# Kernel optimization log

Measured on AMD Instinct MI355X. Metric: run time of the kernel, lower is better.

Reference implementation:

```python
"""Hybrid decoder layer: parallel DSA-style indexer-selected sparse attention and
FoX-style forgetting attention over the same RMS-normalised input, merged by
per-channel sigmoid gates (Griffin-style) and one output projection, then a
SwiGLU FFN and a gated per-layer input embedding, then a final RMSNorm.

Inputs:  x (BATCH, SEQ, D_MODEL) f32, p (DEPTH, BATCH, SEQ, 256) f32,
         positions (BATCH, SEQ) int32, per-layer parameters stacked on DEPTH.
Output:  (BATCH, SEQ, D_MODEL).
"""
import jax
import jax.numpy as jnp
from jax import lax
import numpy as np

D_MODEL = 2048
BATCH = 2
SEQ = 4096
DEPTH = 1

HEAD_DIM = 128
HA = 8
HA_KV = 2
H_IDX = 16
D_IDX = 64
TOPK_MAX = 256
HB = 8
ROPE_THETA = 500000.0
ROT_A = HEAD_DIM // 4
ROT_IDX = D_IDX // 4
Q_BLOCK = 128
D_FF = -(-8 * D_MODEL // (3 * 256)) * 256
D_PLE = 256
EPS = 1e-6
NEG_INF = float('-inf')

SPLIT_SIZES = (
    HA * HEAD_DIM,
    HA_KV * HEAD_DIM,
    HA_KV * HEAD_DIM,
    H_IDX * D_IDX,
    D_IDX,
    H_IDX,
    HB * HEAD_DIM,
    HB * HEAD_DIM,
    HB * HEAD_DIM,
    HB,
    D_MODEL,
    D_MODEL,
)
N_IN = sum(SPLIT_SIZES)


def rmsnorm(x, g):
    xf = x.astype(jnp.float32)
    xf = xf * lax.rsqrt(jnp.mean(xf * xf, axis=-1, keepdims=True) + EPS)
    return (xf * g.astype(jnp.float32)).astype(x.dtype)


def partial_rope(x, pos, rot):
    half = rot // 2
    inv_freq = ROPE_THETA ** (-jnp.arange(half, dtype=jnp.float32) / half)
    ang = pos.astype(jnp.float32)[:, :, None] * inv_freq
    cos = jnp.cos(ang)[:, :, None, :]
    sin = jnp.sin(ang)[:, :, None, :]
    x1 = x[..., :half].astype(jnp.float32)
    x2 = x[..., half:rot].astype(jnp.float32)
    rotated = jnp.concatenate([x1 * cos - x2 * sin, x2 * cos + x1 * sin], axis=-1).astype(x.dtype)
    return jnp.concatenate([rotated, x[..., rot:]], axis=-1)


def to_blocks(a):
    b, t = a.shape[:2]
    return jnp.moveaxis(a.reshape(b, t // Q_BLOCK, Q_BLOCK, *a.shape[2:]), 1, 0)


def from_blocks(a):
    a = jnp.moveaxis(a, 0, 1)
    return a.reshape(a.shape[0], a.shape[1] * a.shape[2], *a.shape[3:])


def dsa_sparse_attention(q, k, v, q_idx, k_idx, w_idx, top_k):
    t_len = q.shape[1]
    group = HA // HA_KV
    scale = HEAD_DIM ** -0.5
    key_pos = jnp.arange(t_len)
    t_blocks = key_pos.reshape(t_len // Q_BLOCK, Q_BLOCK)
    gather = jax.vmap(lambda table, idx: table[idx])

    def block(args):
        qb, qib, wib, tb = args
        nb = qb.shape[0]
        dots = jnp.einsum('bqhd,bsd->bqhs', qib, k_idx).astype(jnp.float32)
        score = jnp.einsum('bqh,bqhs->bqs', wib.astype(jnp.float32), jax.nn.relu(dots))
        causal = key_pos[None, :] <= tb[:, None]
        score = jnp.where(causal[None], score, NEG_INF)
        _, sel = lax.top_k(score, top_k)
        valid = sel <= tb[None, :, None]
        k_sel = gather(k, sel)
        v_sel = gather(v, sel)
        qg = qb.reshape(nb, Q_BLOCK, HA_KV, group, HEAD_DIM)
        logits = jnp.einsum('bqngd,bqsnd->bqngs', qg, k_sel).astype(jnp.float32) * scale
        logits = jnp.where(valid[:, :, None, None, :], logits, NEG_INF)
        prob = jax.nn.softmax(logits, axis=-1).astype(v.dtype)
        out = jnp.einsum('bqngs,bqsnd->bqngd', prob, v_sel)
        return out.reshape(nb, Q_BLOCK, HA * HEAD_DIM)

    out = lax.map(block, (to_blocks(q), to_blocks(q_idx), to_blocks(w_idx), t_blocks))
    return from_blocks(out)


def forgetting_attention(q, k, v, log_fcum):
    t_len = q.shape[1]
    scale = HEAD_DIM ** -0.5
    key_pos = jnp.arange(t_len)
    t_blocks = key_pos.reshape(t_len // Q_BLOCK, Q_BLOCK)
    c_keys = jnp.swapaxes(log_fcum, 1, 2)

    def block(args):
        qb, cb, tb = args
        nb = qb.shape[0]
        logits = jnp.einsum('bqhd,bshd->bhqs', qb, k).astype(jnp.float32) * scale
        logits = logits + jnp.swapaxes(cb, 1, 2)[..., None] - c_keys[:, :, None, :]
        causal = key_pos[None, :] <= tb[:, None]
        logits = jnp.where(causal[None, None], logits, NEG_INF)
        prob = jax.nn.softmax(logits, axis=-1).astype(v.dtype)
        out = jnp.einsum('bhqs,bshd->bqhd', prob, v)
        return out.reshape(nb, Q_BLOCK, HB * HEAD_DIM)

    out = lax.map(block, (to_blocks(q), to_blocks(log_fcum), t_blocks))
    return from_blocks(out)


def setup_inputs(seed: int = 0) -> dict:
    key = jax.random.key(seed)
    ks = jax.random.split(key, 17)
    f32 = jnp.float32

    def normal(k, shape, fan_in):
        return jax.random.normal(k, shape, f32) * fan_in ** -0.5

    def gain(k, shape):
        return 1.0 + 0.05 * jax.random.normal(k, shape, f32)

    wa = HA * HEAD_DIM
    wb = HB * HEAD_DIM
    return {
        'x': jax.random.normal(ks[0], (BATCH, SEQ, D_MODEL), f32),
        'p': jax.random.normal(ks[1], (DEPTH, BATCH, SEQ, D_PLE), f32),
        'positions': jnp.broadcast_to(jnp.arange(SEQ, dtype=jnp.int32), (BATCH, SEQ)),
        'g_mix': gain(ks[2], (DEPTH, D_MODEL)),
        'w_in': normal(ks[3], (DEPTH, D_MODEL, N_IN), D_MODEL),
        'b_f': 1.0 + 0.5 * jax.random.normal(ks[4], (DEPTH, HB), f32),
        'w_o_a': normal(ks[5], (DEPTH, wa, D_MODEL), wa),
        'w_o_b': normal(ks[6], (DEPTH, wb, D_MODEL), wb),
        'w_out': normal(ks[7], (DEPTH, D_MODEL, D_MODEL), D_MODEL),
        'g_ffn': gain(ks[8], (DEPTH, D_MODEL)),
        'w_ffn_gate': normal(ks[9], (DEPTH, D_MODEL, D_FF), D_MODEL),
        'w_ffn_up': normal(ks[10], (DEPTH, D_MODEL, D_FF), D_MODEL),
        'w_ffn_down': normal(ks[11], (DEPTH, D_FF, D_MODEL), D_FF),
        'g_ple': gain(ks[12], (DEPTH, D_MODEL)),
        'w_ple_gate': normal(ks[13], (DEPTH, D_MODEL, D_MODEL), D_MODEL),
        'w_ple_proj': normal(ks[14], (DEPTH, D_PLE, D_MODEL), D_PLE),
        'g_final': gain(ks[15], (D_MODEL,)),
    }


def reference(x, p, positions, g_mix, w_in, b_f, w_o_a, w_o_b, w_out, g_ffn,
              w_ffn_gate, w_ffn_up, w_ffn_down, g_ple, w_ple_gate, w_ple_proj, g_final):
    b, t_len, _ = x.shape
    top_k = min(TOPK_MAX, t_len // 4)
    split_at = [int(s) for s in np.cumsum(SPLIT_SIZES)[:-1]]
    for i in range(DEPTH):
        h = rmsnorm(x, g_mix[i])
        proj = h @ w_in[i]
        (q_a, k_a, v_a, q_i, k_i, w_i, q_b, k_b, v_b, f_b, gate_a, gate_b) = jnp.split(proj, split_at, axis=-1)

        q_a = partial_rope(q_a.reshape(b, t_len, HA, HEAD_DIM), positions, ROT_A)
        k_a = partial_rope(k_a.reshape(b, t_len, HA_KV, HEAD_DIM), positions, ROT_A)
        v_a = v_a.reshape(b, t_len, HA_KV, HEAD_DIM)
        q_i = partial_rope(q_i.reshape(b, t_len, H_IDX, D_IDX), positions, ROT_IDX)
        k_i = partial_rope(k_i[:, :, None, :], positions, ROT_IDX)[:, :, 0, :]
        w_i = w_i * (H_IDX ** -0.5 * D_IDX ** -0.5)
        out_a = dsa_sparse_attention(q_a, k_a, v_a, q_i, k_i, w_i, top_k)

        log_f = jax.nn.log_sigmoid(f_b.astype(jnp.float32) + b_f[i].astype(jnp.float32))
        log_fcum = jnp.cumsum(log_f, axis=1)
        out_b = forgetting_attention(q_b.reshape(b, t_len, HB, HEAD_DIM),
                                     k_b.reshape(b, t_len, HB, HEAD_DIM),
                                     v_b.reshape(b, t_len, HB, HEAD_DIM), log_fcum)

        y_a = out_a @ w_o_a[i]
        y_b = out_b @ w_o_b[i]
        mixed = jax.nn.sigmoid(gate_a) * y_a + jax.nn.sigmoid(gate_b) * y_b
        x = x + mixed @ w_out[i]

        h = rmsnorm(x, g_ffn[i])
        x = x + (jax.nn.silu(h @ w_ffn_gate[i]) * (h @ w_ffn_up[i])) @ w_ffn_down[i]

        h = rmsnorm(x, g_ple[i])
        x = x + jax.nn.sigmoid(h @ w_ple_gate[i]) * (p[i] @ w_ple_proj[i])
    return rmsnorm(x, g_final)
```

## Files before the change

### kernel.hip

```cpp
#include <hip/hip_runtime.h>
#include <hip/hip_cooperative_groups.h>
#include <stdint.h>
#include <cstdio>

#define LAS __attribute__((address_space(3)))
typedef _Float16 h16;
typedef _Float16 h16x8 __attribute__((ext_vector_type(8)));
typedef _Float16 h16x4 __attribute__((ext_vector_type(4)));
typedef _Float16 h16x2 __attribute__((ext_vector_type(2)));
typedef float f32x4 __attribute__((ext_vector_type(4)));
typedef float f32x2 __attribute__((ext_vector_type(2)));
typedef unsigned u32x4 __attribute__((ext_vector_type(4)));
typedef unsigned u32x2 __attribute__((ext_vector_type(2)));
typedef unsigned long long u64;
__device__ __forceinline__ int lane_id() { int r; asm volatile("v_mbcnt_lo_u32_b32 %0, -1, 0\n\tv_mbcnt_hi_u32_b32 %0, -1, %0" : "=v"(r)); return r; }

constexpr int NBATCH = 2, T = 4096, MTOK = NBATCH * T, DM = 2048;
constexpr int HA = 8, HAKV = 2, HIDX = 16, DIDX = 64, HB = 8, HD = 128;
constexpr int N_IN = 9816, N_INP = 9984, DFF = 5632, DPLE = 256, TOPK = 256;
constexpr float EPS = 1e-6f;
constexpr float ATT_SCALE = 0.08838834764831845f;

constexpr size_t MiB = 1u << 20;
constexpr size_t WS_CTL = 0;
// ... 128 lines not shown

__device__ __forceinline__ void st4h(h16* p, f32x4 v) { h16x4 o; o[0] = (h16)v[0]; o[1] = (h16)v[1]; o[2] = (h16)v[2]; o[3] = (h16)v[3]; *(h16x4*)p = o; }
__device__ __forceinline__ f32x4 ld4h(const h16* p) { const h16x4 o = *(const h16x4*)p; return (f32x4){(float)o[0], (float)o[1], (float)o[2], (float)o[3]}; }
__device__ __forceinline__ float sigmoidf_(float x) { return __builtin_amdgcn_rcpf(1.0f + __expf(-x)); }
__device__ __forceinline__ float logsigmoidf_(float z) { return fminf(z, 0.f) - __logf(1.0f + __expf(-fabsf(z))); }
__device__ __forceinline__ float wave_sum(float v) {
#pragma unroll
    for (int o = 1; o < 64; o <<= 1) v += __shfl_xor(v, o);
    return v;
}

struct EpiInProj {
    unsigned char* ws; const float* b_f;
    __device__ __forceinline__ void operator()(const Acc& acc, const Unit& u, int wr, int wc, int fr, int fq) const {
        const int pn = u.pn, row0 = u.pm * 256 + wr * 64 + fr;
        const float* ROPE = (const float*)(ws + WS_ROPE);
#pragma unroll
        for (int ai = 0; ai < 2; ++ai)
#pragma unroll
            for (int m = 0; m < 4; ++m) {
                const int row = row0 + ai * 128 + m * 16, b = row >> 12, t = row & 4095;
                const float* rp = ROPE + (size_t)row * 48;
#pragma unroll
                for (int bj = 0; bj < 2; ++bj) {
                    f32x4 v0 = acc[ai][bj][m][0], v1 = acc[ai][bj][m][1];
                    const int d0 = 32 * wc + 4 * fq;
                    if (pn < 6) {
                        size_t off;
                        if (pn < 4) off = WS_QA + (((size_t)(b * HA + pn * 2 + bj) * T + t) * HD) * 2;
                        else off = (pn == 4 ? WS_KA : WS_VA) + (((size_t)(b * HAKV + bj) * T + t) * HD) * 2;
                        h16* dst = (h16*)(ws + off);
                        if (pn < 5 && wc == 0) {
                            const f32x4 c = *(const f32x4*)(rp + 4 * fq), s = *(const f32x4*)(rp + 16 + 4 * fq);
                            const f32x4 y0 = v0 * c - v1 * s, y1 = v1 * c + v0 * s; v0 = y0; v1 = y1;
                        }
                        st4h(dst + d0, v0); st4h(dst + d0 + 16, v1);
                    } else if (pn < 11) {
                        const bool is_q = pn < 10;
                        if (is_q || bj == 0) {
                            if (is_q || wc < 2) {
                                const int dd = 32 * (wc & 1) + 4 * fq;
                                const size_t off = is_q ? WS_QI + ((size_t)row * 1024 + ((pn - 6) * 4 + 2 * bj + (wc >> 1)) * 64) * 2 : WS_KI + ((size_t)row * 64) * 2;
                                h16* dst = (h16*)(ws + off);
                                if ((wc & 1) == 0) {
                                    f32x4 pr;
#pragma unroll
                                    for (int j = 0; j < 4; ++j) pr[j] = __shfl_xor(v0[j], 32);
                                    const f32x4 c = *(const f32x4*)(rp + 32 + 4 * (fq & 1)), s = *(const f32x4*)(rp + 40 + 4 * (fq & 1));
                                    v0 = (fq < 2) ? (v0 * c - pr * s) : (v0 * c + pr * s);
                                }
                                st4h(dst + dd, v0); st4h(dst + dd + 16, v1);
                            } else if (wc == 2) {
                                *(f32x4*)((float*)(ws + WS_WI) + (size_t)row * 16 + 4 * fq) = v0 * 0.03125f;
                                if (fq < 2) { const f32x4 bf = *(const f32x4*)(b_f + 4 * fq); f32x4 o;
#pragma unroll
                                    for (int j = 0; j < 4; ++j) o[j] = logsigmoidf_(v1[j] + bf[j]);
                                    *(f32x4*)((float*)(ws + WS_LOGF) + (size_t)row * 8 + 4 * fq) = o; }
                            }
                        }
                    } else if (pn < 23) {
                        const int q = pn - 11, which = q >> 2, head = (q & 3) * 2 + bj;
                        h16* dst = (h16*)(ws + WS_QB + (size_t)which * (WS_KB - WS_QB)) + ((size_t)(b * HB + head) * T + t) * HD;
                        st4h(dst + d0, v0); st4h(dst + d0 + 16, v1);
                    } else {
                        const int q = pn - 23; const int col = (q & 7) * 256 + 128 * bj + d0;
                        h16* base = (h16*)(ws + WS_SIGA + (size_t)(q >> 3) * (WS_SIGB - WS_SIGA));
#pragma unroll
                        for (int j = 0; j < 4; ++j) { v0[j] = sigmoidf_(v0[j]); v1[j] = sigmoidf_(v1[j]); }
                        st4h(base + (size_t)row * DM + col, v0); st4h(base + (size_t)row * DM + col + 16, v1);
                    }
                }
            }
    }
};
static_assert(WS_VB - WS_KB == WS_KB - WS_QB, "QB/KB/VB equally spaced");
template <bool FIRST> struct EpiGate {
    const h16* SIG; h16* MIXED;
    __device__ __forceinline__ void operator()(const Acc& acc, const Unit& u, int wr, int wc, int fr, int fq) const {
        const int row0 = u.pm * 256 + wr * 64 + fr, col0 = u.pn * 256 + 32 * wc + 4 * fq;
#pragma unroll
        for (int ai = 0; ai < 2; ++ai)
#pragma unroll
            for (int m = 0; m < 4; ++m)
#pragma unroll
                for (int bj = 0; bj < 2; ++bj)
#pragma unroll
                    for (int n = 0; n < 2; ++n) { const size_t off = (size_t)(row0 + ai * 128 + m * 16) * DM + col0 + bj * 128 + n * 16;
                        f32x4 v = ld4h(SIG + off) * acc[ai][bj][m][n]; if (!FIRST) v += ld4h(MIXED + off); st4h(MIXED + off, v); }
    }
};
__device__ __forceinline__ float sumsq4(f32x4 v) { return (v[0] * v[0] + v[1] * v[1]) + (v[2] * v[2] + v[3] * v[3]); }
struct EpiResidNorm {
    const float* BASE; float* OUT; h16* XH; float* RS;
    __device__ __forceinline__ void operator()(const Acc& acc, const Unit& u, int wr, int wc, int fr, int fq) const {
        const int row0 = u.pm * 256 + wr * 64 + fr, col0 = u.pn * 256 + 32 * wc + 4 * fq;
#pragma unroll
        for (int ai = 0; ai < 2; ++ai)
#pragma unroll
            for (int m = 0; m < 4; ++m) { const int row = row0 + ai * 128 + m * 16; float ss = 0.f;
#pragma unroll
                for (int bj = 0; bj < 2; ++bj)
#pragma unroll
                    for (int n = 0; n < 2; ++n) { const size_t off = (size_t)row * DM + col0 + bj * 128 + n * 16;
                        const f32x4 v = *(const f32x4*)(BASE + off) + acc[ai][bj][m][n]; *(f32x4*)(OUT + off) = v; st4h(XH + off, v); ss += sumsq4(v); }
                ss += __shfl_xor(ss, 16); ss += __shfl_xor(ss, 32);
                if (fq == 0) atomicAdd(RS + row, ss); }
    }
};
struct EpiSwiGLU {
    h16* ACT; const float* RS;
    __device__ __forceinline__ void operator()(const Acc& acc, const Unit& u, int wr, int wc, int fr, int fq) const {
        const int row0 = u.pm * 256 + wr * 64 + fr;
#pragma unroll
        for (int ai = 0; ai < 2; ++ai)
#pragma unroll
            for (int m = 0; m < 4; ++m) { const int row = row0 + ai * 128 + m * 16; const float r = __builtin_amdgcn_rsqf(RS[row] * (1.0f / DM) + EPS);
#pragma unroll
                for (int bj = 0; bj < 2; ++bj) { const f32x4 g = acc[ai][bj][m][0] * r, uu = acc[ai][bj][m][1] * r; f32x4 o;
#pragma unroll
                    for (int j = 0; j < 4; ++j) o[j] = g[j] * sigmoidf_(g[j]) * uu[j];
                    st4h(ACT + (size_t)row * DFF + 16 * (u.pn * 8 + bj * 4 + wc) + 4 * fq, o); } }
    }
};
struct EpiStoreH {
    h16* O; int ldc;
    __device__ __forceinline__ void operator()(const Acc& acc, const Unit& u, int wr, int wc, int fr, int fq) const {
        const int row0 = u.pm * 256 + wr * 64 + fr, col0 = u.pn * 256 + 32 * wc + 4 * fq;
#pragma unroll
        for (int ai = 0; ai < 2; ++ai)
#pragma unroll
            for (int m = 0; m < 4; ++m)
#pragma unroll
                for (int bj = 0; bj < 2; ++bj)
#pragma unroll
                    for (int n = 0; n < 2; ++n) st4h(O + (size_t)(row0 + ai * 128 + m * 16) * ldc + col0 + bj * 128 + n * 16, acc[ai][bj][m][n]);
    }
};
struct EpiPLE {
    const h16* PP; float* X; const float* RSIN; float* RSOUT;
    __device__ __forceinline__ void operator()(const Acc& acc, const Unit& u, int wr, int wc, int fr, int fq) const {
        const int row0 = u.pm * 256 + wr * 64 + fr, col0 = u.pn * 256 + 32 * wc + 4 * fq;
#pragma unroll
        for (int ai = 0; ai < 2; ++ai)
#pragma unroll
            for (int m = 0; m < 4; ++m) { const int row = row0 + ai * 128 + m * 16; const float r = __builtin_amdgcn_rsqf(RSIN[row] * (1.0f / DM) + EPS); float ss = 0.f;
#pragma unroll
                for (int bj = 0; bj < 2; ++bj)
#pragma unroll
                    for (int n = 0; n < 2; ++n) { const size_t off = (size_t)row * DM + col0 + bj * 128 + n * 16;
                        const f32x4 a = acc[ai][bj][m][n] * r, pp = ld4h(PP + off); f32x4 x = *(const f32x4*)(X + off);
#pragma unroll
                        for (int j = 0; j < 4; ++j) x[j] += sigmoidf_(a[j]) * pp[j];
                        *(f32x4*)(X + off) = x; ss += sumsq4(x); }
                ss += __shfl_xor(ss, 16); ss += __shfl_xor(ss, 32);
                if (fq == 0) atomicAdd(RSOUT + row, ss); }
    }
};

__device__ __forceinline__ int map_in(int p) {
    if (p < 2560) return p;
    if (p < 2816) { const int c = p - 2560; if (c < 64) return 2560 + c; if (c < 80) return 2624 + (c - 64); if (c < 88) return 5712 + (c - 80); return -1; }
    const int q = p - 2816; if (q < 3072) return 2640 + q; return 5720 + (q - 3072);
}
template <int MODE>
__device__ __forceinline__ const float* tr_src(const float* W0, const float* W1, int Nsrc, int n) {
    if (MODE == 0) return n < Nsrc ? W0 + n : nullptr;
    if (MODE == 1) { const int c = map_in(n); return c >= 0 ? W0 + c : nullptr; }
    return (((n >> 4) & 1) ? W1 : W0) + 16 * (n >> 5) + (n & 15);
}
template <int MODE>
__device__ __forceinline__ void ph_transpose(const float* W0, const float* W1, const float* gk, int K, int Nsrc, h16* WT, int Nphys, LAS float* scr, int gw, int NGW, int lane) {
    const int nblk = Nphys / 32, nitems = (K / 64) * nblk;
    const int lr = lane >> 3, lc = (lane & 7) * 4;
    f32x4 cur[8], nxt[8];
    int item = gw;
    if (item < nitems) { const int kb = item / nblk, nb = item % nblk; const float* src = tr_src<MODE>(W0, W1, Nsrc, 32 * nb + lc);
#pragma unroll
        for (int i = 0; i < 8; ++i) cur[i] = src ? *(const f32x4*)(src + (size_t)(64 * kb + lr + 8 * i) * Nsrc) : (f32x4){0.f, 0.f, 0.f, 0.f}; }
    for (; item < nitems; item += NGW) {
        const int kb = item / nblk, nb = item % nblk, k0 = 64 * kb, n0 = 32 * nb;
        const int itn = item + NGW;
        if (itn < nitems) { const int kbn = itn / nblk, nbn = itn % nblk; const float* src = tr_src<MODE>(W0, W1, Nsrc, 32 * nbn + lc);
#pragma unroll
            for (int i = 0; i < 8; ++i) nxt[i] = src ? *(const f32x4*)(src + (size_t)(64 * kbn + lr + 8 * i) * Nsrc) : (f32x4){0.f, 0.f, 0.f, 0.f}; }
#pragma unroll
        for (int i = 0; i < 8; ++i) { LAS float* d = scr + (lr + 8 * i) * 33 + lc; const float gg = gk ? gk[k0 + lr + 8 * i] : 1.0f; d[0] = cur[i][0] * gg; d[1] = cur[i][1] * gg; d[2] = cur[i][2] * gg; d[3] = cur[i][3] * gg; }
        __builtin_amdgcn_wave_barrier(); asm volatile("s_waitcnt lgkmcnt(0)" ::: "memory");
        const int c = lane & 7;
#pragma unroll
        for (int j = 0; j < 4; ++j) { const int nn = (lane >> 3) + 8 * j; const LAS float* sp = scr + (8 * c) * 33 + nn;
            h16x8 o;
#pragma unroll
            for (int e = 0; e < 8; ++e) o[e] = (h16)sp[e * 33];
            *(h16x8*)(WT + (size_t)(n0 + nn) * K + k0 + 8 * c) = o; }
        __builtin_amdgcn_wave_barrier(); asm volatile("s_waitcnt lgkmcnt(0)" ::: "memory");
#pragma unroll
        for (int i = 0; i < 8; ++i) cur[i] = nxt[i];
    }
}
__device__ __forceinline__ void sincos_f32arg(float ang, float& sn, float& cs) {
    const double a = (double)ang;
    const double rev = a * 0.15915494309189535;
    const double fr = rev - __builtin_rint(rev);
    const double q4 = fr * 4.0; const double qi = __builtin_rint(q4); const int qq = ((int)qi) & 3;
    const double r = (q4 - qi) * 1.5707963267948966;
    const double r2 = r * r;
    const double s = r * (1.0 + r2 * (-1.0 / 6 + r2 * (1.0 / 120 + r2 * (-1.0 / 5040 + r2 * (1.0 / 362880 + r2 * (-1.0 / 39916800))))));
    const double c = 1.0 + r2 * (-0.5 + r2 * (1.0 / 24 + r2 * (-1.0 / 720 + r2 * (1.0 / 40320 + r2 * (-1.0 / 3628800 + r2 * (1.0 / 479001600))))));
    double so, co;
    if (qq == 0) { so = s; co = c; } else if (qq == 1) { so = c; co = -s; } else if (qq == 2) { so = -s; co = -c; } else { so = -c; co = s; }
    sn = (float)so; cs = (float)co;
}
__device__ __forceinline__ void ph_rope(const int* pos, float* ROPE, int gtid, int NGT) {
    for (int idx = gtid; idx < MTOK * 24; idx += NGT) {
        const int tok = idx / 24, i = idx % 24, k = i < 16 ? i : 2 * (i - 16);
        float f = 0x1.000000p+0f;
        f = k == 1 ? 0x1.c2ef76p-2f : f; f = k == 2 ? 0x1.8d275ep-3f : f; f = k == 3 ? 0x1.5dc95ap-4f : f; f = k == 4 ? 0x1.341190p-5f : f; f = k == 5 ? 0x1.0f5384p-6f : f;
        f = k == 6 ? 0x1.ddee9cp-8f : f; f = k == 7 ? 0x1.a4ee3ep-9f : f; f = k == 8 ? 0x1.72ba44p-10f : f; f = k == 9 ? 0x1.468318p-11f : f; f = k == 10 ? 0x1.1f91f0p-12f : f;
        f = k == 11 ? 0x1.fa8b84p-14f : f; f = k == 12 ? 0x1.be218ap-15f : f; f = k == 13 ? 0x1.88ec22p-16f : f; f = k == 14 ? 0x1.5a0f50p-17f : f; f = k == 15 ? 0x1.30c94ep-18f : f;
        const float ang = (float)pos[tok] * f;
        float sn, cs; sincos_f32arg(ang, sn, cs);
        float* rp = ROPE + (size_t)tok * 48;
        if (i < 16) { rp[i] = cs; rp[16 + i] = sn; } else { rp[32 + (i - 16)] = cs; rp[40 + (i - 16)] = sn; }
    }
}
template <bool TO_F32>
__device__ __forceinline__ void ph_rmsnorm(const float* X, const float* g, h16* OUTH, float* OUTF, int gw, int NGW, int lane) {
    for (int row = gw; row < MTOK; row += NGW) {
        const f32x4* xr = (const f32x4*)(X + (size_t)row * DM) + lane;
        f32x4 v[8]; float s = 0.f;
#pragma unroll
        for (int j = 0; j < 8; ++j) { v[j] = xr[64 * j]; s += (v[j][0] * v[j][0] + v[j][1] * v[j][1]) + (v[j][2] * v[j][2] + v[j][3] * v[j][3]); }
        const float r = 1.0f / sqrtf(wave_sum(s) * (1.0f / DM) + EPS);
#pragma unroll
        for (int j = 0; j < 8; ++j) { const f32x4 gg = *((const f32x4*)g + lane + 64 * j); const f32x4 o = v[j] * r * gg;
            if (TO_F32) *((f32x4*)(OUTF + (size_t)row * DM) + lane + 64 * j) = o; else st4h(OUTH + (size_t)row * DM + 4 * (lane + 64 * j), o); }
    }
}
__device__ __forceinline__ void ph_final(float* X, const float* g, const float* RS, int gw, int NGW, int lane) {
    for (int row = gw; row < MTOK; row += NGW) {
        f32x4* xr = (f32x4*)(X + (size_t)row * DM) + lane; const float r = __builtin_amdgcn_rsqf(RS[row] * (1.0f / DM) + EPS);
        f32x4 v[8];
#pragma unroll
        for (int j = 0; j < 8; ++j) v[j] = xr[64 * j];
#pragma unroll
        for (int j = 0; j < 8; ++j) xr[64 * j] = v[j] * r * *((const f32x4*)g + lane + 64 * j);
    }
}
__device__ __forceinline__ void ph_cumsum(const float* LOGF, float* CBS, int bh, int lane) {
    const int b = bh >> 3, h = bh & 7;
    float v[64];
#pragma unroll
    for (int it = 0; it < 64; ++it) v[it] = LOGF[(size_t)(b * T + it * 64 + lane) * 8 + h];
    float run = 0.f;
#pragma unroll
    for (int it = 0; it < 64; ++it) {
        float x = v[it];
#pragma unroll
        for (int o = 1; o < 64; o <<= 1) { const float nb = __shfl_up(x, o); if (lane >= o) x += nb; }
        CBS[(size_t)bh * T + it * 64 + lane] = (run + x) * -11.313708498984761f;
        run += __shfl(x, 63);
    }
}

__device__ __forceinline__ unsigned fkey(float f) { const unsigned u = __float_as_uint(f + 0.0f); return (u & 0x80000000u) ? ~u : (u | 0x80000000u); }
__device__ __forceinline__ unsigned count_ge(const unsigned (&key)[64], unsigned th, int nj) {
    unsigned c = 0;
#pragma unroll
    for (int j8 = 0; j8 < 8; ++j8) {
        if (8 * j8 < nj) {
#pragma unroll
            for (int j = 8 * j8; j < 8 * j8 + 8; ++j) c += (key[j] >= th) ? 1u : 0u;
        }
    }
#pragma unroll
    for (int o = 1; o < 64; o <<= 1) c += __shfl_xor(c, o);
    return c;
}
__device__ __forceinline__ u64 topk_select(const unsigned (&key)[64], int nvalid, int lane) {
    u64 myword = 0;
    if (nvalid <= TOPK) {
#pragma unroll
        for (int j = 0; j < 64; ++j) { const u64 bal = __ballot(key[j] != 0u); if (lane == j) myword = bal; }
    } else {
        unsigned th = 0u; bool exact = false;
        for (int bit = 31; bit >= 0; --bit) { const unsigned tc = th | (1u << bit); const unsigned c = count_ge(key, tc, (nvalid + 63) >> 6); if (c >= (unsigned)TOPK) th = tc; if (c == (unsigned)TOPK) { exact = true; break; } }
        if (exact) {
#pragma unroll
            for (int j = 0; j < 64; ++j) { const u64 bal = __ballot(key[j] >= th); if (lane == j) myword = bal; }
        } else {
            unsigned cgt = 0;
#pragma unroll
            for (int j = 0; j < 64; ++j) cgt += (unsigned)__builtin_popcountll(__ballot(key[j] > th));
            int need = TOPK - (int)cgt;
#pragma unroll
            for (int j = 0; j < 64; ++j) { u64 eq = __ballot(key[j] == th); const u64 gt = __ballot(key[j] > th);
                int pc = __builtin_popcountll(eq);
                while (pc > need) { eq &= ~(1ull << (63 - __builtin_clzll(eq))); --pc; }
                need -= pc; if (lane == j) myword = gt | eq; }
        }
    }
    return myword;
}
__device__ __forceinline__ void ph_topk_naive(const h16* QI, const h16* KI, const float* WI, u64* MASK, LAS float* qs, LAS unsigned* ks, int gw, int NGW, int lane) {
    for (int row = gw; row < MTOK; row += NGW) {
        const int b = row >> 12, t = row & 4095;
        { const h16* qp = QI + (size_t)row * 1024 + lane * 16;
#pragma unroll
          for (int i = 0; i < 16; ++i) qs[lane * 16 + i] = (float)qp[i]; }
        if (lane < 16) qs[1024 + lane] = WI[(size_t)row * 16 + lane];
        __builtin_amdgcn_wave_barrier(); asm volatile("s_waitcnt lgkmcnt(0)" ::: "memory");
#pragma unroll 1
        for (int j = 0; j < 64; ++j) {
            unsigned kk = 0u;
            const int s = 64 * j + lane;
            if (s <= t) {
                float kf[64];
                const h16x8* kp = (const h16x8*)(KI + (size_t)(b * T + s) * 64);
#pragma unroll
                for (int c = 0; c < 8; ++c) { const h16x8 kv = kp[c];
#pragma unroll
                    for (int e = 0; e < 8; ++e) kf[c * 8 + e] = (float)kv[e]; }
                float sc = 0.f;
#pragma unroll 1
                for (int h = 0; h < 16; ++h) { float d = 0.f;
#pragma unroll
                    for (int e = 0; e < 64; ++e) d = fmaf(qs[h * 64 + e], kf[e], d);
                    sc = fmaf(qs[1024 + h], fmaxf(d, 0.f), sc); }
                kk = fkey(sc);
            }
            ks[j * 64 + lane] = kk;
        }
        __builtin_amdgcn_wave_barrier(); asm volatile("s_waitcnt lgkmcnt(0)" ::: "memory");
        unsigned key[64];
#pragma unroll
        for (int j = 0; j < 64; ++j) key[j] = ks[j * 64 + lane];
        MASK[(size_t)row * 64 + lane] = topk_select(key, t + 1, lane);
        __builtin_amdgcn_wave_barrier(); asm volatile("s_waitcnt lgkmcnt(0)" ::: "memory");
    }
}


namespace idx {
typedef short s16x8 __attribute__((ext_vector_type(8)));
typedef float f32x16 __attribute__((ext_vector_type(16)));
constexpr int CHK = 128, CHB = CHK * 128;
__device__ __forceinline__ unsigned half_sum(unsigned v) {
#pragma unroll
    for (int o = 1; o < 32; o <<= 1) v += __shfl_xor(v, o);
    return v;
}
__device__ __forceinline__ void run_group(unsigned char* ws, char* lds, unsigned* scr, int b, int g, int wv) {
    int tid = wv * 64 + lane_id(); asm volatile("" : "+v"(tid));
    const int wid = __builtin_amdgcn_readfirstlane(tid >> 6), lane = tid & 63, c = lane & 31, hi = lane >> 5;
    const int t0 = 16 * g + 2 * wid, t = t0 + hi, row = b * T + t, tmaxblk = 16 * g + 15, nch = (tmaxblk >> 7) + 1;
    const h16* QI = (const h16*)(ws + WS_QI); const char* KIb = (const char*)ws + WS_KI + (size_t)b * T * 128; const float* WI = (const float*)(ws + WS_WI);
    s16x8 A[4];
    { const int rho = c, qsel = (rho >> 2) & 1, head = (rho & 3) + 4 * (rho >> 3);
      const h16* qp = QI + (size_t)(b * T + t0 + qsel) * 1024 + head * 64 + 8 * hi;
#pragma unroll
      for (int ks = 0; ks < 4; ++ks) A[ks] = *reinterpret_cast<const s16x8*>(qp + 16 * ks); }
    float w[16];
    { const f32x4* wp = (const f32x4*)(WI + (size_t)row * 16);
#pragma unroll
      for (int i = 0; i < 4; ++i) { const f32x4 v = wp[i]; w[4 * i] = v[0]; w[4 * i + 1] = v[1]; w[4 * i + 2] = v[2]; w[4 * i + 3] = v[3]; } }
    const int pr0 = tid >> 3, pp = tid & 7;
    const unsigned g_off = (unsigned)(pr0 * 128 + pp * 16);
    const int l_off0 = pr0 * 128 + ((pp ^ ((pr0 >> 1) & 7)) << 4), l_off1 = l_off0 + 64 * 128;
    const int rd_base = c * 128; const int sw = (c >> 1) & 7;
    int rd_off[4];
#pragma unroll
    for (int ks = 0; ks < 4; ++ks) rd_off[ks] = rd_base + (((2 * ks + hi) ^ sw) << 4);
    unsigned* myscr = scr + (size_t)(2 * wid + hi) * T + c;
    s16x8 st0, st1;
    { const char* src = KIb; st0 = *reinterpret_cast<const s16x8*>(src + g_off); st1 = *reinterpret_cast<const s16x8*>(src + 64 * 128 + g_off); }
    *reinterpret_cast<s16x8*>(lds + l_off0) = st0; *reinterpret_cast<s16x8*>(lds + l_off1) = st1;
    __syncthreads();
#pragma unroll 1
    for (int ch = 0; ch < nch; ++ch) {
        const char* buf = lds + (ch & 1) * CHB;
        if (ch + 1 < nch) { const char* src = KIb + (size_t)(ch + 1) * CHB; st0 = *reinterpret_cast<const s16x8*>(src + g_off); st1 = *reinterpret_cast<const s16x8*>(src + 64 * 128 + g_off); }
#pragma unroll
        for (int st = 0; st < 4; ++st) {
            f32x16 acc = {};
#pragma unroll
            for (int ks = 0; ks < 4; ++ks) { const s16x8 Bf = *reinterpret_cast<const s16x8*>(buf + st * 4096 + rd_off[ks]);
                acc = __builtin_amdgcn_mfma_f32_32x32x16_f16(__builtin_bit_cast(h16x8, A[ks]), __builtin_bit_cast(h16x8, Bf), acc, 0, 0, 0); }
            float sc = 0.f;
#pragma unroll
            for (int r = 0; r < 16; ++r) sc = fmaf(w[r], fmaxf(acc[r], 0.f), sc);
            const int sidx = ch * CHK + st * 32 + c;
            myscr[ch * CHK + st * 32] = (sidx <= t) ? fkey(sc) : 0u;
        }
        if (ch + 1 < nch) { char* dst = lds + ((ch + 1) & 1) * CHB; *reinterpret_cast<s16x8*>(dst + l_off0) = st0; *reinterpret_cast<s16x8*>(dst + l_off1) = st1; }
        __syncthreads();
    }
    asm volatile("s_waitcnt vmcnt(0)" ::: "memory");
    u64* MASK = (u64*)(ws + WS_MASK);
#pragma unroll 1
    for (int qq = 0; qq < 2; ++qq) {
        const int tq = t0 + qq, nj = (tq >> 6) + 1;
        const unsigned* src = scr + (size_t)(2 * wid + qq) * T + lane;
        unsigned key[64];
#pragma unroll
        for (int j = 0; j < 64; ++j) key[j] = (j < nj) ? __hip_atomic_load(src + 64 * j, __ATOMIC_RELAXED, __HIP_MEMORY_SCOPE_AGENT) : 0u;
        MASK[(size_t)(b * T + tq) * 64 + lane] = topk_select(key, tq + 1, lane);
    }
}
}

namespace att {
constexpr int NW = 8, QBLK = 32, KVBLK = 64, QB = NW * QBLK, D = 128;
constexpr int SHM_V = KVBLK * D * 2, SHM_K = KVBLK * D * 2;
constexpr int LDS_NEED = 2 * SHM_V + 2 * SHM_K + NW * 64 * 4;
constexpr float THR = 8.f, SCALE = 0.08838834764831845f;
typedef short s16x8 __attribute__((ext_vector_type(8)));
typedef short s16x4 __attribute__((ext_vector_type(4)));
typedef float f32x16 __attribute__((ext_vector_type(16)));
#define KSWZ(row, colB) ((row) * 256 + ((colB) ^ (((row) & 7) << 4)))
#define SBAR() __builtin_amdgcn_sched_barrier(0)
__device__ __forceinline__ int v_st(int k, int c) { const int kk = (k & ~0xC) | ((k & 4) << 1) | ((k & 8) >> 1); return ((kk >> 3) * 4 + (c >> 5)) * 512 + ((kk & 7) * 32 + (c & 31)) * 2; }
__device__ __forceinline__ int v_rd_base(int lane) { return ((lane & 3) << 3) | (((lane >> 2) & 3) << 6) | (((lane >> 4) & 1) << 5) | (((lane >> 5) & 1) << 8); }
constexpr int v_rd_off(int d0, int ks, int half) { return d0 * 512 + ks * 4096 + half * 2048; }
__device__ __forceinline__ int crow(int r, int hi) { return (r & 3) + 8 * (r >> 2) + 4 * hi; }
__device__ __forceinline__ unsigned cvtpk(float lo, float hi) { unsigned r; asm volatile("v_cvt_pk_f16_f32 %0, %1, %2" : "=v"(r) : "v"(lo), "v"(hi)); return r; }
__device__ __forceinline__ f32x16 mfma16(s16x8 a, s16x8 b, f32x16 c) { return __builtin_amdgcn_mfma_f32_32x32x16_f16(__builtin_bit_cast(h16x8, a), __builtin_bit_cast(h16x8, b), c, 0, 0, 0); }
__device__ __forceinline__ s16x8 load8(const h16* p) { return *reinterpret_cast<const s16x8*>(p); }
__device__ __forceinline__ void mask_causal(f32x16& p0, f32x16& p1, int dq) {
    const float NEG = -__builtin_inff();
#pragma unroll
    for (int r = 0; r < 16; ++r) { const int c = (r & 3) + 8 * (r >> 2); if (dq - c < 0) p0[r] = NEG; if (dq - c - 32 < 0) p1[r] = NEG; }
}
__device__ __forceinline__ void mask_bits(f32x16& p0, f32x16& p1, u64 w, int hi) {
    const float NEG = -__builtin_inff();
    const unsigned lo = (unsigned)w >> (4 * hi), up = (unsigned)(w >> 32) >> (4 * hi);
#pragma unroll
    for (int r = 0; r < 16; ++r) { const int c = (r & 3) + 8 * (r >> 2); if (!((lo >> c) & 1u)) p0[r] = NEG; if (!((up >> c) & 1u)) p1[r] = NEG; }
}
__device__ __forceinline__ void partialSM(f32x16& p0, f32x16& p1, float& m_reg, float& mn, float& alpha) {
    float pmax = p0[0]; for (int r = 1; r < 16; ++r) pmax = fmaxf(pmax, p0[r]); for (int r = 0; r < 16; ++r) pmax = fmaxf(pmax, p1[r]);
    { auto rr = __builtin_amdgcn_permlane32_swap(__float_as_uint(pmax), __float_as_uint(pmax), false, false);
      pmax = fmaxf(__uint_as_float(rr[0]), __uint_as_float(rr[1])); }
    constexpr float C2 = 1.4426950408889634f * SCALE;
    if (__builtin_expect(__all((pmax - m_reg) * SCALE <= THR), 1)) { mn = m_reg; alpha = 1.f; }
    else { mn = fmaxf(m_reg, pmax); alpha = __builtin_amdgcn_exp2f((m_reg - mn) * C2); m_reg = mn; }
    const float mnL = -mn * C2;
    for (int r = 0; r < 16; ++r) p0[r] = fmaf(p0[r], C2, mnL); for (int r = 0; r < 16; ++r) p1[r] = fmaf(p1[r], C2, mnL);
    for (int r = 0; r < 16; ++r) p0[r] = __builtin_amdgcn_exp2f(p0[r]);
}
__device__ __forceinline__ void finishSM(f32x16& p0, f32x16& p1, float alpha, float& l_reg, s16x8& pa0, s16x8& pa1, s16x8& pa2, s16x8& pa3) {
    for (int r = 0; r < 16; ++r) p1[r] = __builtin_amdgcn_exp2f(p1[r]);
    float ps = 0; for (int r = 0; r < 16; ++r) ps += p0[r]; for (int r = 0; r < 16; ++r) ps += p1[r];
    { auto rr = __builtin_amdgcn_permlane32_swap(__float_as_uint(ps), __float_as_uint(ps), false, false);
      ps = __uint_as_float(rr[0]) + __uint_as_float(rr[1]); }
    l_reg = l_reg * alpha + ps;
#define PK4(P, B_, OUT) do { unsigned a0 = cvtpk(P[B_+0], P[B_+1]), a1 = cvtpk(P[B_+2], P[B_+3]);                          \
        unsigned b0 = cvtpk(P[B_+4], P[B_+5]), b1 = cvtpk(P[B_+6], P[B_+7]);                                             \
        auto r0 = __builtin_amdgcn_permlane32_swap(a0, b0, false, false); auto r1 = __builtin_amdgcn_permlane32_swap(a1, b1, false, false); \
        u32x4 w = {r0[0], r1[0], r0[1], r1[1]}; OUT = *reinterpret_cast<s16x8*>(&w); } while (0)
    PK4(p0, 0, pa0); PK4(p0, 8, pa1); PK4(p1, 0, pa2); PK4(p1, 8, pa3);
#undef PK4
}
template <int KB>
__device__ __forceinline__ void qkt(f32x16& p0, f32x16& p1, const char* K_lds, int r32, int hi, const s16x8* qr) {
    const char* kb[4];
#pragma unroll
    for (int dd = 0; dd < 4; ++dd) kb[dd] = K_lds + KB * SHM_K + KSWZ(r32, (dd * 16 + hi * 8) * 2);
#pragma unroll
    for (int d0 = 0; d0 < 8; ++d0) { const char* a = kb[d0 & 3] + (d0 >> 2) * 128;
        s16x8 b0 = *reinterpret_cast<const s16x8*>(a);
        s16x8 b1 = *reinterpret_cast<const s16x8*>(a + 32 * 256);
        p0 = mfma16(b0, qr[d0], p0);
        p1 = mfma16(b1, qr[d0], p1); }
}
template <int VB>
__device__ __forceinline__ void pv_tile(f32x16* o, int vb0, s16x8 pa0, s16x8 pa1, s16x8 pa2, s16x8 pa3) {
#define TRRD(dst, off) asm volatile("ds_read_b64_tr_b16 %0, %1 offset:%2" : "=&v"(dst) : "v"(vb0), "i"(off) : "memory")
#define PV_D0(d0) do { s16x4 l0, l1, l2, l3, h0, h1, h2, h3; constexpr int b_ = VB * SHM_V + v_rd_off(d0, 0, 0); \
        TRRD(l0, b_); TRRD(h0, b_ + 2048); TRRD(l1, b_ + 4096); TRRD(h1, b_ + 6144); TRRD(l2, b_ + 8192); TRRD(h2, b_ + 10240); TRRD(l3, b_ + 12288); TRRD(h3, b_ + 14336); \
        asm volatile("s_waitcnt lgkmcnt(0)" ::: "memory"); SBAR();   \
        o[d0] = mfma16(pa0, (s16x8){l0[0], l0[1], l0[2], l0[3], h0[0], h0[1], h0[2], h0[3]}, o[d0]);   \
        o[d0] = mfma16(pa1, (s16x8){l1[0], l1[1], l1[2], l1[3], h1[0], h1[1], h1[2], h1[3]}, o[d0]);   \
        o[d0] = mfma16(pa2, (s16x8){l2[0], l2[1], l2[2], l2[3], h2[0], h2[1], h2[2], h2[3]}, o[d0]);   \
        o[d0] = mfma16(pa3, (s16x8){l3[0], l3[1], l3[2], l3[3], h3[0], h3[1], h3[2], h3[3]}, o[d0]); } while (0)
    PV_D0(0); PV_D0(1); PV_D0(2); PV_D0(3);
#undef PV_D0
#undef TRRD
}
struct BlockRef { const char* Q; const char* K; const char* V; char* O; int P0; const char* NBQ; const char* MK; };
struct Seam { s16x8 qr[8]; s16x8 st_v0, st_v1, st_k0, st_k1; };
#define LD16(base, off) (*reinterpret_cast<const s16x8*>((base) + (off)))
#define VMW() asm volatile("s_waitcnt vmcnt(0)" ::: "memory")
#define VMWN(n) asm volatile("s_waitcnt vmcnt(%0)" :: "i"(n) : "memory")
#define SLOAD_H(Kp, Vp, k0) do { const char* vb_ = (Vp) + (size_t)(k0) * (D * 2); const char* kb_ = (Kp) + (size_t)(k0) * (D * 2); \
        S.st_v0 = LD16(vb_, st_off); S.st_v1 = LD16(vb_ + 32 * D * 2, st_off); S.st_k0 = LD16(kb_, st_off); S.st_k1 = LD16(kb_ + 32 * D * 2, st_off); } while (0)
#define SWRITE_HK(bf) do { *(s16x8*)(K_lds + (bf) * SHM_K + kws) = S.st_k0; *(s16x8*)(K_lds + (bf) * SHM_K + kws + 32 * 256) = S.st_k1; } while (0)
#define SWRITE_HV(bf) do { *(s16x8*)(V_lds + (bf) * SHM_V + vst0) = S.st_v0; *(s16x8*)(V_lds + (bf) * SHM_V + vst1) = S.st_v1; } while (0)
#define SWRITE_H(bf) do { SWRITE_HV(bf); SWRITE_HK(bf); } while (0)
__device__ __forceinline__ void prime(const BlockRef& cur, char* lds, Seam& S, int wv) {
    int tid = wv * 64 + lane_id(); asm volatile("" : "+v"(tid));
    const int wid = __builtin_amdgcn_readfirstlane(tid >> 6), lane = tid & 63, r32 = lane & 31, hi = lane >> 5;
    const int sr = tid >> 4, sc = (tid & 15) * 8, kws = KSWZ(sr, sc * 2); char* K_lds = lds + 2 * SHM_V;
    const unsigned st_off = (unsigned)(sr * D + sc) * 2u, q_off = (unsigned)((wid * QBLK + r32) * D + hi * 8) * 2u;
#pragma unroll
    for (int d0 = 0; d0 < 8; ++d0) S.qr[d0] = LD16(cur.Q + d0 * 32, q_off);
    SLOAD_H(cur.K, cur.V, 0); VMW(); SWRITE_HK(0);
    __syncthreads();
}
template <bool MIXB>
__device__ __forceinline__ void block(const BlockRef& cur, const BlockRef& nxt, char* lds, Seam& S, int wv) {
    int tid = wv * 64 + lane_id(); asm volatile("" : "+v"(tid));
    const int wid = __builtin_amdgcn_readfirstlane(tid >> 6), lane = tid & 63, r32 = lane & 31, hi = lane >> 5;
    const int NT = cur.P0 / KVBLK + 4;
    const int qlo = cur.P0 + wid * QBLK, qm = qlo + r32 - 4 * hi;
    char* V_lds = lds; char* K_lds = lds + 2 * SHM_V;
    float* wsf = (float*)(lds + 2 * SHM_V + 2 * SHM_K) + wid * 64; float* li_l = wsf, * al_l = wsf + 32;
    float m_reg = -1e30f, l_reg = 0; f32x16 o[4] = {};
    const int sr = tid >> 4, sc = (tid & 15) * 8, vst0 = v_st(sr, sc), vst1 = v_st(32 + sr, sc), kws = KSWZ(sr, sc * 2);
    const int vb0 = (int)(uintptr_t)V_lds + v_rd_base(lane);
    const unsigned st_off = (unsigned)(sr * D + sc) * 2u, q_off = (unsigned)((wid * QBLK + r32) * D + hi * 8) * 2u;
    const unsigned nb_off = (unsigned)hi * 16u, mk_off = (unsigned)(wid * QBLK + r32) * 512u;
    const char* Kh = cur.K; const char* Vh = cur.V;
    const char* bias_l = lds + LDS_NEED;
    if (MIXB) { const float nbref = *(const float*)(cur.NBQ + (size_t)(cur.P0 + QB - 1) * 4);
        for (int i = tid; i < cur.P0 + QB; i += NW * 64) ((float*)bias_l)[i] = ((const float*)cur.NBQ)[i] - nbref;
        __syncthreads(); }
#define RESC(a) do { if (__any((a) < 1.f)) { if (hi == 0) al_l[r32] = (a); asm volatile("s_waitcnt lgkmcnt(0)" ::: "memory");              \
                     for (int d_ = 0; d_ < 4; ++d_) for (int r = 0; r < 16; ++r) o[d_][r] *= al_l[crow(r, hi)]; } } while (0)
#define KBASE(t) ((t) * KVBLK)
#define PINIT(P0_, P1_, t) do { if (MIXB) { const char* nb_ = bias_l + KBASE(t) * 4 + nb_off; _Pragma("unroll") for (int g_ = 0; g_ < 4; ++g_) { \
            const f32x4 b0_ = *(const f32x4*)(nb_ + 32 * g_), b1_ = *(const f32x4*)(nb_ + 128 + 32 * g_); \
            _Pragma("unroll") for (int j_ = 0; j_ < 4; ++j_) { P0_[4 * g_ + j_] = b0_[j_]; P1_[4 * g_ + j_] = b1_[j_]; } } } else { P0_ = f32x16{}; P1_ = f32x16{}; } } while (0)
#define MKW(t) (*(const u64*)(cur.MK + (size_t)(t) * 8 + mk_off))
#define MASKT(P0_, P1_, t, MW_) do { if (MIXB) { const int kb_ = KBASE(t); if (kb_ + KVBLK - 1 > qlo) mask_causal(P0_, P1_, qm - kb_); } else mask_bits(P0_, P1_, MW_, hi); } while (0)
    f32x16 pA0, pA1, pB0, pB1; float mnA, mnB, alA, alB; s16x8 pa0, pa1, pa2, pa3;
    u64 mwA = 0, mwB = 0;
    if (!MIXB) { mwA = MKW(0); if (NT > 1) mwB = MKW(1); }
    PINIT(pA0, pA1, 0);
    if (NT > 1) PINIT(pB0, pB1, 1);
    SWRITE_HV(0); SBAR();
    if (NT > 1) SLOAD_H(Kh, Vh, KBASE(1));
    SBAR(); qkt<0>(pA0, pA1, K_lds, r32, hi, S.qr);
    MASKT(pA0, pA1, 0, mwA); if (!MIXB) { if (NT > 2) mwA = MKW(2); }
    partialSM(pA0, pA1, m_reg, mnA, alA);
    if (NT > 1) { VMW(); SWRITE_H(1); }
    __syncthreads();
#define HALF_STEP(PX0, PX1, mnX, alX, MWX, PY0, PY1, alY, t, KB, VB, SB) do {                                               \
        SBAR(); qkt<KB>(PX0, PX1, K_lds, r32, hi, S.qr);                                                                      \
        finishSM(PY0, PY1, alY, l_reg, pa0, pa1, pa2, pa3); SBAR();                                                           \
        if ((t) + 1 < NT) { PINIT(PY0, PY1, (t) + 1); SLOAD_H(Kh, Vh, KBASE((t) + 1)); SBAR(); }                             \
        pv_tile<VB>(o, vb0, pa0, pa1, pa2, pa3); MASKT(PX0, PX1, (t), MWX); if (!MIXB) { if ((t) + 2 < NT) MWX = MKW((t) + 2); } \
        partialSM(PX0, PX1, m_reg, mnX, alX);                                                                                 \
        __syncthreads();                                                                                                      \
        if ((t) + 1 < NT) { VMW(); SWRITE_H(SB); }                                                                            \
        RESC(alX); __syncthreads(); } while (0)
    for (int t = 1; t + 1 < NT; t += 2) {
        HALF_STEP(pB0, pB1, mnB, alB, mwB, pA0, pA1, alA, t, 1, 0, 0);
        HALF_STEP(pA0, pA1, mnA, alA, mwA, pB0, pB1, alB, t + 1, 0, 1, 1);
    }
    const bool even = (NT & 1) == 0;
    if (even) { SBAR(); qkt<1>(pB0, pB1, K_lds, r32, hi, S.qr); SBAR(); }
    SLOAD_H(nxt.K, nxt.V, 0); SBAR();
#pragma unroll
    for (int d0 = 0; d0 < 8; ++d0) S.qr[d0] = LD16(nxt.Q + d0 * 32, q_off);
    SBAR();
    finishSM(pA0, pA1, alA, l_reg, pa0, pa1, pa2, pa3); SBAR();
    pv_tile<0>(o, vb0, pa0, pa1, pa2, pa3);
    if (even) { MASKT(pB0, pB1, NT - 1, mwB); partialSM(pB0, pB1, m_reg, mnB, alB); __syncthreads(); RESC(alB);
        finishSM(pB0, pB1, alB, l_reg, pa0, pa1, pa2, pa3); SBAR(); pv_tile<1>(o, vb0, pa0, pa1, pa2, pa3); }
    SBAR(); VMWN(8); SWRITE_HK(0); SBAR();
    if (hi == 0) li_l[r32] = l_reg; asm volatile("s_waitcnt lgkmcnt(0)" ::: "memory");
    float rli[16];
#pragma unroll
    for (int r = 0; r < 16; ++r) rli[r] = __builtin_amdgcn_rcpf(li_l[crow(r, hi)]);
    const unsigned o_off = (unsigned)((wid * QBLK + 4 * hi) * 1024 + r32) * 2u;
#pragma unroll
    for (int r = 0; r < 16; ++r) {
#pragma unroll
        for (int d0 = 0; d0 < 4; ++d0) { const float v = o[d0][r] * rli[r];
            const float vn = __shfl_xor(v, 1);
            if ((r32 & 1) == 0) *(unsigned*)(cur.O + (size_t)(((r & 3) + 8 * (r >> 2)) * 2048 + d0 * 64) + o_off) = cvtpk(v, vn); } }
    __syncthreads();
#undef RESC
#undef KBASE
#undef PINIT
#undef MKW
#undef MASKT
#undef HALF_STEP
}
#undef LD16
#undef VMW
#undef VMWN
#undef SLOAD_H
#undef SWRITE_HK
#undef SWRITE_HV
#undef SWRITE_H
__device__ __forceinline__ BlockRef make_ref(bool mixb, unsigned char* ws, int bh, int qb) {
    const int b = bh >> 3, h = bh & 7, kvh = mixb ? bh : (b * HAKV + (h >> 2));
    BlockRef r;
    r.Q = (const char*)ws + (mixb ? WS_QB : WS_QA) + ((size_t)bh * T + (size_t)qb * QB) * D * 2;
    r.K = (const char*)ws + (mixb ? WS_KB : WS_KA) + (size_t)kvh * T * D * 2;
    r.V = (const char*)ws + (mixb ? WS_VB : WS_VA) + (size_t)kvh * T * D * 2;
    r.O = (char*)ws + (mixb ? WS_OUTB : WS_OUTA) + ((size_t)(b * T + qb * QB) * 1024 + h * D) * 2;
    r.P0 = qb * QB;
    r.NBQ = (const char*)ws + WS_CB + (size_t)bh * T * 4;
    r.MK = (const char*)ws + WS_MASK + (size_t)(b * T + qb * QB) * 64 * 8;
    return r;
}
template <bool MIXB>
__device__ __forceinline__ void run_item(int item, unsigned char* ws, char* lds, int wv) {
    const int bh = (item >> 3) & 15, x = item & 7;
    Seam S;
    BlockRef cur = make_ref(MIXB, ws, bh, x);
    prime(cur, lds, S, wv);
#pragma unroll 1
    for (int pass = 0; pass < 2; ++pass) {
        const BlockRef nxt = make_ref(MIXB, ws, bh, 15 - x);
        block<MIXB>(cur, nxt, lds, S, wv);
        cur = nxt;
    }
}
}


#define XB_TMO      128
#define XB_XCNT(j)  (256  + 64 * (j))
#define XB_XSUB(j)  (1280 + 64 * (j))
#define XB_XGEN(j)  (2304 + 64 * (j))
#define XB_TOP      3328
#define XB_TOPGEN   3392
#define XCD_BAR_WORDS 3456
#define XB_SPIN_CAP (1u << 24)
__device__ __forceinline__ unsigned xb_ld(unsigned* p)              { return __hip_atomic_load(p, __ATOMIC_RELAXED, __HIP_MEMORY_SCOPE_AGENT); }
__device__ __forceinline__ unsigned xb_add(unsigned* p, unsigned v) { return __hip_atomic_fetch_add(p, v, __ATOMIC_RELAXED, __HIP_MEMORY_SCOPE_AGENT); }
__device__ __forceinline__ unsigned xb_xcc_id() { return (unsigned)__builtin_amdgcn_s_getreg((3 << 11) | 20) & 0xFu; }
#define XB_SPIN(cond, bar) do { unsigned _sp = 0; while (cond) { __builtin_amdgcn_s_sleep(1); \
    if ((++_sp & 255u) == 0u) { if (xb_ld(&(bar)[XB_TMO])) break; if (_sp > XB_SPIN_CAP) { atomicAdd(&(bar)[XB_TMO], 1u); break; } } } } while (0)
struct XcdBarrier { unsigned* bar; unsigned x; volatile LAS unsigned* st; };
__device__ __forceinline__ XcdBarrier xcd_barrier_post(unsigned* bar, volatile LAS unsigned* st, int wv) {
    XcdBarrier b; b.bar = bar; b.x = xb_xcc_id(); b.st = st;
    if (wv == 0 && lane_id() == 0) (void)xb_add(&bar[XB_XCNT(b.x)], 1u);
    return b;
}
__device__ __forceinline__ void xcd_barrier_complete(unsigned* bar, unsigned x, unsigned& nloc, unsigned& nx) {
    const unsigned G = gridDim.x * gridDim.y * gridDim.z;
    unsigned sum, cnt, mine, sp = 0u;
    for (;;) {
        sum = 0u; cnt = 0u; mine = 0u;
#pragma unroll
        for (unsigned j = 0; j < 16; ++j) { const unsigned c = xb_ld(&bar[XB_XCNT(j)]); sum += c; cnt += (c > 0u) ? 1u : 0u; mine = (j == x) ? c : mine; }
        if (sum == G) break;
        __builtin_amdgcn_s_sleep(1);
        if ((++sp & 255u) == 0u) { if (xb_ld(&bar[XB_TMO])) break; if (sp > XB_SPIN_CAP) { atomicAdd(&bar[XB_TMO], 1u); break; } }
    }
    nloc = mine > 0u ? mine : 1u; nx = cnt > 0u ? cnt : 1u;
}
__device__ __forceinline__ void xcd_barrier(const XcdBarrier& b, int wv) {
    asm volatile("s_waitcnt vmcnt(0)" ::: "memory");
    __syncthreads();
    if (wv == 0 && lane_id() == 0) {
        unsigned* bar = b.bar;
        __builtin_amdgcn_s_waitcnt(0);
        unsigned nloc = b.st[0], nx = b.st[1];
        if (nloc == 0u) { xcd_barrier_complete(bar, b.x, nloc, nx); b.st[0] = nloc; b.st[1] = nx; }
        const unsigned old = xb_add(&bar[XB_XSUB(b.x)], 1u);
        const unsigned gen = old / nloc;
        if (old + 1u == (gen + 1u) * nloc) {
            __builtin_amdgcn_fence(__ATOMIC_RELEASE, "agent");
            asm volatile("s_waitcnt vmcnt(0)" ::: "memory");
            const unsigned og = xb_add(&bar[XB_TOP], 1u);
            const unsigned tg = og / nx;
            if (og + 1u == (tg + 1u) * nx) xb_add(&bar[XB_TOPGEN], 1u);
            else XB_SPIN(xb_ld(&bar[XB_TOPGEN]) == tg, bar);
            __builtin_amdgcn_fence(__ATOMIC_ACQUIRE, "agent");
            xb_add(&bar[XB_XGEN(b.x)], 1u);
            asm volatile("s_waitcnt vmcnt(0)" ::: "memory");
        } else {
            XB_SPIN(xb_ld(&bar[XB_XGEN(b.x)]) == gen, bar);
            __builtin_amdgcn_fence(__ATOMIC_ACQUIRE, "agent");
            asm volatile("s_waitcnt vmcnt(0)" ::: "memory");
        }
    }
    __syncthreads();
}

namespace cg = cooperative_groups;
#ifndef PROBE_DUP
#define PROBE_DUP 0
#endif
#define REP(k) for (int rep_ = 0; rep_ < (((PROBE_DUP) >> (k)) & 1) + 1; ++rep_)
constexpr int LDS_BYTES = pg8::STAGE_BYTES + 256;
constexpr int CW_BAR = 4096;
struct Params { const float* in[17]; float* out; unsigned char* ws; };
template <class Epi>
__device__ __forceinline__ void run_gemm(LAS unsigned char* lds, const h16* A, const h16* Bt, int M, int N, int K, const Epi& e, int wv) {
    pg8::Gemm g{A, Bt, M, N, K}; pg8::StaticOrder S; S.init(M, N, (int)gridDim.x, (int)blockIdx.x);
    pg8::gemm_phase<Epi>(lds, g, S, e, wv);
}
__global__ void __launch_bounds__(512, 2) mega_fwd(Params P) {
    extern __shared__ __attribute__((aligned(16))) unsigned char lds_raw[];
    LAS unsigned char* lds = (LAS unsigned char*)lds_raw;
    const int wv = __builtin_amdgcn_readfirstlane(threadIdx.x >> 6);
    volatile LAS unsigned* bst = (volatile LAS unsigned*)(lds + pg8::STAGE_BYTES);
    if (wv == 0 && lane_id() < 2) bst[lane_id()] = 0u;
    __syncthreads();
    const XcdBarrier xbar = xcd_barrier_post((unsigned*)(P.ws + WS_CTL) + CW_BAR, bst, wv);
#define GRID_BAR() xcd_barrier(xbar, wv)
#define IDS() int lane = lane_id(); asm volatile("" : "+v"(lane)); const int wave = wv, tid = wave * 64 + lane, gw = blockIdx.x * 8 + wave, NGW = gridDim.x * 8; (void)tid; (void)gw; (void)NGW
    const float* x = P.in[0]; const float* p = P.in[1]; const int* pos = (const int*)P.in[2];
// ... 82 lines not shown
```

Before: 1.590 ms.

## Replace bitwise threshold search in top-k with three-level radix histogram select

Top-k selection of indexer scores moves from a 32-step bitwise binary search, which needs a full wave-wide count per bit, to a three-level radix histogram (11/11/10 bits) built with LDS atomics in per-wave scratch. Rows with at most TOPK valid keys skip selection and mark every nonzero key directly. ReLU is rewritten as an integer compare on the float bits, and an empty asm pins the A and w fragments in registers. The histogram path adds LDS traffic and atomic contention, and it assumes LDS space is free beyond the double buffer.

```diff
diff --git a/kernel.hip b/kernel.hip
--- a/kernel.hip
+++ b/kernel.hip
@@ -454,6 +454,71 @@
     }
     return myword;
 }
+template <int LVL>
+__device__ __forceinline__ void hist_level(const unsigned (&key)[64], int nj, int lane, LAS unsigned* hist, unsigned& prefix, unsigned& need, unsigned& cnt_eq) {
+    constexpr int SH = LVL == 0 ? 21 : (LVL == 1 ? 10 : 0), PSH = LVL == 1 ? 21 : 10, NB = LVL == 2 ? 10 : 11;
+#pragma unroll
+    for (int i = 0; i < 8; ++i) *(LAS u32x4*)(hist + lane * 32 + 4 * i) = (u32x4){0u, 0u, 0u, 0u};
+    asm volatile("s_waitcnt lgkmcnt(0)" ::: "memory"); __builtin_amdgcn_wave_barrier();
+#pragma unroll
+    for (int j8 = 0; j8 < 8; ++j8) {
+        if (8 * j8 < nj) {
+            if (LVL == 0) {
+#pragma unroll
+                for (int j = 8 * j8; j < 8 * j8 + 8; ++j) __hip_atomic_fetch_add(hist + (key[j] >> 21), 1u, __ATOMIC_RELAXED, __HIP_MEMORY_SCOPE_WORKGROUP);
+            } else {
+                bool any = false;
+#pragma unroll
+                for (int j = 8 * j8; j < 8 * j8 + 8; ++j) any = any || ((key[j] >> PSH) == prefix);
+                if (LVL == 1 || __any(any)) {
+#pragma unroll
+                    for (int j = 8 * j8; j < 8 * j8 + 8; ++j) { const unsigned k = key[j];
+                        if ((k >> PSH) == prefix) __hip_atomic_fetch_add(hist + ((k >> SH) & ((1u << NB) - 1u)), 1u, __ATOMIC_RELAXED, __HIP_MEMORY_SCOPE_WORKGROUP); }
+                }
+            }
+        }
+    }
+    asm volatile("s_waitcnt lgkmcnt(0)" ::: "memory"); __builtin_amdgcn_wave_barrier();
+    unsigned s = 0;
+#pragma unroll
+    for (int i = 0; i < 8; ++i) { const u32x4 v = *(const LAS u32x4*)(hist + lane * 32 + 4 * i); s += (v[0] + v[1]) + (v[2] + v[3]); }
+    unsigned S = s;
+#pragma unroll
+    for (int o = 1; o < 64; o <<= 1) { const unsigned nb = __shfl_down(S, o); if (lane + o < 64) S += nb; }
+    const int L = 63 - __builtin_clzll(__ballot(S >= need));
+    const unsigned aboveL = __shfl(S - s, L);
+    const int bi = lane & 31;
+    const unsigned hb = hist[L * 32 + bi];
+    unsigned R = hb;
+#pragma unroll
+    for (int o = 1; o < 32; o <<= 1) { const unsigned nb = __shfl_down(R, o); if (bi + o < 32) R += nb; }
+    const int B = 31 - __builtin_clz((unsigned)__ballot(aboveL + R >= need));
+    const unsigned abB = __shfl(aboveL + R - hb, B);
+    cnt_eq = __shfl(hb, B);
+    prefix = (prefix << NB) | (unsigned)(L * 32 + B);
+    need -= abB;
+    __builtin_amdgcn_wave_barrier();
+}
+__device__ __forceinline__ u64 topk_select_hist(const unsigned (&key)[64], int nvalid, int lane, LAS unsigned* hist) {
+    const int nj = (nvalid + 63) >> 6;
+    unsigned prefix = 0, need = TOPK, cnt_eq = 0;
+    hist_level<0>(key, nj, lane, hist, prefix, need, cnt_eq);
+    hist_level<1>(key, nj, lane, hist, prefix, need, cnt_eq);
+    hist_level<2>(key, nj, lane, hist, prefix, need, cnt_eq);
+    u64 mw = 0;
+    if (need == cnt_eq) {
+#pragma unroll
+        for (int j = 0; j < 64; ++j) { const u64 bal = __ballot(key[j] >= prefix); if (lane == j) mw = bal; }
+    } else {
+        int nd = (int)need;
+#pragma unroll
+        for (int j = 0; j < 64; ++j) { u64 eq = __ballot(key[j] == prefix); const u64 gt = __ballot(key[j] > prefix);
+            int pc = __builtin_popcountll(eq);
+            while (pc > nd) { eq &= ~(1ull << (63 - __builtin_clzll(eq))); --pc; }
+            nd -= pc; if (lane == j) mw = gt | eq; }
+    }
+    return mw;
+}
 __device__ __forceinline__ void ph_topk_naive(const h16* QI, const h16* KI, const float* WI, u64* MASK, LAS float* qs, LAS unsigned* ks, int gw, int NGW, int lane) {
     for (int row = gw; row < MTOK; row += NGW) {
         const int b = row >> 12, t = row & 4095;
@@ -524,6 +589,7 @@
 #pragma unroll
     for (int ks = 0; ks < 4; ++ks) rd_off[ks] = rd_base + (((2 * ks + hi) ^ sw) << 4);
     unsigned* myscr = scr + (size_t)(2 * wid + hi) * T + c;
+    asm volatile("" :: "v"(A[0]), "v"(A[1]), "v"(A[2]), "v"(A[3]), "v"(w[0]), "v"(w[4]), "v"(w[8]), "v"(w[12]));
     s16x8 st0, st1;
     { const char* src = KIb; st0 = *reinterpret_cast<const s16x8*>(src + g_off); st1 = *reinterpret_cast<const s16x8*>(src + 64 * 128 + g_off); }
     *reinterpret_cast<s16x8*>(lds + l_off0) = st0; *reinterpret_cast<s16x8*>(lds + l_off1) = st1;
@@ -540,7 +606,7 @@
                 acc = __builtin_amdgcn_mfma_f32_32x32x16_f16(__builtin_bit_cast(h16x8, A[ks]), __builtin_bit_cast(h16x8, Bf), acc, 0, 0, 0); }
             float sc = 0.f;
 #pragma unroll
-            for (int r = 0; r < 16; ++r) sc = fmaf(w[r], fmaxf(acc[r], 0.f), sc);
+            for (int r = 0; r < 16; ++r) { const int ri = __float_as_int(acc[r]); sc = fmaf(w[r], __int_as_float(ri > 0 ? ri : 0), sc); }
             const int sidx = ch * CHK + st * 32 + c;
             myscr[ch * CHK + st * 32] = (sidx <= t) ? fkey(sc) : 0u;
         }
@@ -556,7 +622,13 @@
         unsigned key[64];
 #pragma unroll
         for (int j = 0; j < 64; ++j) key[j] = (j < nj) ? __hip_atomic_load(src + 64 * j, __ATOMIC_RELAXED, __HIP_MEMORY_SCOPE_AGENT) : 0u;
-        MASK[(size_t)(b * T + tq) * 64 + lane] = topk_select(key, tq + 1, lane);
+        u64 mw;
+        if (tq + 1 <= TOPK) {
+            mw = 0;
+#pragma unroll
+            for (int j = 0; j < 4; ++j) { const u64 bal = __ballot(key[j] != 0u); if (lane == j) mw = bal; }
+        } else mw = topk_select_hist(key, tq + 1, lane, (LAS unsigned*)(lds + 2 * CHB + wid * 8192));
+        MASK[(size_t)(b * T + tq) * 64 + lane] = mw;
     }
 }
 }
```

After: 1.555 ms. 1.02x faster.
